# Performance work log

Hardware: AMD Instinct MI355X
Metric: run time of the kernel (lower is better)

## Reference

```python
"""One inference step of a streaming hybrid encoder trunk (GLA linear attention + gated short convolution in parallel branches with sigmoid merge gates, SwiGLU channel mixer, RMSNorm pre-norm, adaLN conditioning).

Inputs:
  x_prompt   (BATCH, SEQ, D_MODEL)          first SEQ frames of BATCH new streams (positions 0..SEQ-1)
  x_sample   (DEC_BATCH, DEC_SEQ, D_MODEL)  next DEC_SEQ frames of DEC_BATCH running streams (positions PAST_LEN..)
  c_prompt   (BATCH, D_MODEL)               per-sequence conditioning vectors, prompt group
  c_sample   (DEC_BATCH, D_MODEL)           per-sequence conditioning vectors, sample group
  state_gla  (DEPTH, DEC_BATCH, GLA_HEADS, GLA_DK, GLA_DV)  carried GLA matrix state of the sample streams
  cache_conv (DEPTH, DEC_BATCH, CONV_W-1, CONV_DIM)        last 2 conv-input rows of the sample streams
  weights    stacked with a leading DEPTH axis (final norm gain (D_MODEL,))

Returns the tuple
  (y_prompt       (BATCH, SEQ, D_MODEL),
   y_sample       (DEC_BATCH, DEC_SEQ, D_MODEL),
   state_gla_p    (DEPTH, BATCH, GLA_HEADS, GLA_DK, GLA_DV)      GLA state after the prompt frames,
   cache_conv_p   (DEPTH, BATCH, CONV_W-1, CONV_DIM)             last 2 conv-input rows of the prompt,
   state_gla_s    (DEPTH, DEC_BATCH, GLA_HEADS, GLA_DK, GLA_DV)  updated GLA state of the sample streams,
   cache_conv_s   (DEPTH, DEC_BATCH, CONV_W-1, CONV_DIM))        updated conv buffer of the sample streams
"""
import jax, jax.numpy as jnp
from jax import lax
import numpy as np

D_MODEL = 1024
BATCH = 4
SEQ = 4096
DEPTH = 1
DEC_BATCH = 16
DEC_SEQ = 32

CHUNK = 64
GLA_HEADS = 4
GLA_DK = 128
GLA_DV = 256
GLA_KEY = GLA_HEADS * GLA_DK
GLA_VAL = GLA_HEADS * GLA_DV
GLA_RANK = 16
GLA_TAU = 16.0
CONV_DIM = D_MODEL
CONV_W = 3
D_FF = -(-8 * D_MODEL // (3 * 256)) * 256
N_MOD = 6
EPS = 1e-6
IN_SIZES = (GLA_KEY, GLA_KEY, GLA_VAL, GLA_VAL, GLA_RANK, CONV_DIM, CONV_DIM, CONV_DIM, D_MODEL, D_MODEL)
IN_DIM = sum(IN_SIZES)


def rmsnorm(x, g):
    xf = x.astype(jnp.float32)
    xf = xf * lax.rsqrt(jnp.mean(xf * xf, axis=-1, keepdims=True) + EPS)
    return (xf * g.astype(jnp.float32)).astype(x.dtype)


def gla_recurrence(q, k, v, la, S0):
    '''Per-token gated linear attention S_t = diag(a_t) S_{t-1} + k_t^T v_t, o_t = q_t S_t,
    evaluated block-wise (blocks of min(CHUNK, L) frames) with exact per-token causality.
    q, k, la: (B, L, H, DK) f32; v: (B, L, H, DV) f32; S0: (B, H, DK, DV) f32.'''
    Bn, L = q.shape[0], q.shape[1]
    blk = min(CHUNK, L)
    n = L // blk

    def to_blocks(t):
        return jnp.moveaxis(t.reshape((Bn, n, blk) + t.shape[2:]), 1, 0)

    mask = jnp.tril(jnp.ones((blk, blk), bool))[None, :, :, None, None]

    def step(S, inp):
        qb, kb, vb, lb = inp
        bcum = jnp.cumsum(lb, axis=1)
        diff = bcum[:, :, None] - bcum[:, None]
        decay = jnp.exp(jnp.where(mask, diff, -jnp.inf))
        scores = jnp.einsum('bihd,bjhd,bijhd->bhij', qb, kb, decay)
        o = (jnp.einsum('bhij,bjhv->bihv', scores, vb)
             + jnp.einsum('bihd,bhdv->bihv', qb * jnp.exp(bcum), S))
        blast = bcum[:, -1]
        S = (jnp.exp(blast)[..., None] * S
             + jnp.einsum('bjhd,bjhv->bhdv', kb * jnp.exp(blast[:, None] - bcum), vb))
        return S, o

    S, o = lax.scan(step, S0, (to_blocks(q), to_blocks(k), to_blocks(v), to_blocks(la)))
    o = jnp.moveaxis(o, 0, 1).reshape(Bn, L, GLA_HEADS, GLA_DV)
    return S, o


def causal_conv(u, prev, conv_w, conv_b):
    '''Depthwise width-3 causal convolution over positions; prev holds the 2 preceding input rows.'''
    L = u.shape[1]
    up = jnp.concatenate([prev.astype(u.dtype), u], axis=1)
    y = up[:, 0:L] * conv_w[0] + up[:, 1:L + 1] * conv_w[1] + up[:, 2:L + 2] * conv_w[2] + conv_b
    return y, up[:, L:]


def token_mixer(h, S0, conv_prev, w_in, w_alpha, b_alpha, gla_norm_g, w_gla_out, conv_w, conv_b, w_conv_out, w_o):
    Bn, L, _ = h.shape
    z = h @ w_in
    q, k, v, g, a, cb, cc, ch, ga, gb = jnp.split(z, list(np.cumsum(IN_SIZES)[:-1]), axis=-1)
    q = q.reshape(Bn, L, GLA_HEADS, GLA_DK).astype(jnp.float32) * (GLA_DK ** -0.5)
    k = k.reshape(Bn, L, GLA_HEADS, GLA_DK).astype(jnp.float32)
    v = v.reshape(Bn, L, GLA_HEADS, GLA_DV).astype(jnp.float32)
    la = jax.nn.log_sigmoid((a @ w_alpha + b_alpha).astype(jnp.float32)) / GLA_TAU
    la = la.reshape(Bn, L, GLA_HEADS, GLA_DK)
    S_new, o = gla_recurrence(q, k, v, la, S0.astype(jnp.float32))
    o = o * lax.rsqrt(jnp.mean(o * o, axis=-1, keepdims=True) + EPS) * gla_norm_g.astype(jnp.float32)
    o = o.reshape(Bn, L, GLA_VAL).astype(h.dtype) * jax.nn.silu(g)
    y_a = o @ w_gla_out
    conv, new_buf = causal_conv(cc * ch, conv_prev, conv_w, conv_b)
    y_b = (cb * conv) @ w_conv_out
    merged = jax.nn.sigmoid(ga) * y_a + jax.nn.sigmoid(gb) * y_b
    return merged @ w_o, S_new, new_buf


def layer(x, c, S0, conv_prev, p):
    (w_mod, b_mod, norm1_g, w_in, w_alpha, b_alpha, gla_norm_g, w_gla_out,
     conv_w, conv_b, w_conv_out, w_o, norm2_g, w_ffn_in, w_ffn_out) = p
    mod = (c @ w_mod + b_mod)[:, None, :]
    sh1, sc1, g1, sh2, sc2, g2 = jnp.split(mod, N_MOD, axis=-1)
    h = rmsnorm(x, norm1_g) * (1 + sc1) + sh1
    m, S_new, buf = token_mixer(h, S0, conv_prev, w_in, w_alpha, b_alpha, gla_norm_g, w_gla_out,
                                conv_w, conv_b, w_conv_out, w_o)
    x = x + g1 * m
    h = rmsnorm(x, norm2_g) * (1 + sc2) + sh2
    gt, upv = jnp.split(h @ w_ffn_in, 2, axis=-1)
    x = x + g2 * ((jax.nn.silu(gt) * upv) @ w_ffn_out)
    return x, S_new, buf


def setup_inputs(seed: int = 0) -> dict:
    key = jax.random.key(seed)
    ks = jax.random.split(key, 24)
    f32 = jnp.float32
    D = D_MODEL

    def nrm(k, shape, scale):
        return jax.random.normal(k, shape, f32) * scale

    return {
        'x_prompt': nrm(ks[0], (BATCH, SEQ, D), 1.0),
        'x_sample': nrm(ks[1], (DEC_BATCH, DEC_SEQ, D), 1.0),
        'c_prompt': nrm(ks[2], (BATCH, D), 1.0),
        'c_sample': nrm(ks[3], (DEC_BATCH, D), 1.0),
        'state_gla': nrm(ks[4], (DEPTH, DEC_BATCH, GLA_HEADS, GLA_DK, GLA_DV), 0.5),
        'cache_conv': nrm(ks[5], (DEPTH, DEC_BATCH, CONV_W - 1, CONV_DIM), 1.0),
        'w_mod': nrm(ks[6], (DEPTH, D, N_MOD * D), 0.5 * D ** -0.5),
        'b_mod': nrm(ks[7], (DEPTH, N_MOD * D), 0.02),
        'norm1_g': 1.0 + nrm(ks[8], (DEPTH, D), 0.02),
        'w_in': nrm(ks[9], (DEPTH, D, IN_DIM), D ** -0.5),
        'w_alpha': nrm(ks[10], (DEPTH, GLA_RANK, GLA_KEY), GLA_RANK ** -0.5),
        'b_alpha': nrm(ks[11], (DEPTH, GLA_KEY), 0.02),
        'gla_norm_g': 1.0 + nrm(ks[12], (DEPTH, GLA_DV), 0.02),
        'w_gla_out': nrm(ks[13], (DEPTH, GLA_VAL, D), GLA_VAL ** -0.5),
        'conv_w': nrm(ks[14], (DEPTH, CONV_W, CONV_DIM), CONV_W ** -0.5),
        'conv_b': nrm(ks[15], (DEPTH, CONV_DIM), 0.02),
        'w_conv_out': nrm(ks[16], (DEPTH, CONV_DIM, D), CONV_DIM ** -0.5),
        'w_o': nrm(ks[17], (DEPTH, D, D), D ** -0.5),
        'norm2_g': 1.0 + nrm(ks[18], (DEPTH, D), 0.02),
        'w_ffn_in': nrm(ks[19], (DEPTH, D, 2 * D_FF), D ** -0.5),
        'w_ffn_out': nrm(ks[20], (DEPTH, D_FF, D), D_FF ** -0.5),
        'norm_f_g': 1.0 + nrm(ks[21], (D,), 0.02),
    }


def reference(x_prompt, x_sample, c_prompt, c_sample, state_gla, cache_conv, w_mod, b_mod, norm1_g,
              w_in, w_alpha, b_alpha, gla_norm_g, w_gla_out, conv_w, conv_b, w_conv_out, w_o,
              norm2_g, w_ffn_in, w_ffn_out, norm_f_g):
    Bp = x_prompt.shape[0]
    yp, ys = x_prompt, x_sample
    sp_list, cp_list, ss_list, cs_list = [], [], [], []
    for l in range(DEPTH):
        p = (w_mod[l], b_mod[l], norm1_g[l], w_in[l], w_alpha[l], b_alpha[l], gla_norm_g[l],
             w_gla_out[l], conv_w[l], conv_b[l], w_conv_out[l], w_o[l], norm2_g[l],
             w_ffn_in[l], w_ffn_out[l])
        S0_p = jnp.zeros((Bp, GLA_HEADS, GLA_DK, GLA_DV), jnp.float32)
        buf0_p = jnp.zeros((Bp, CONV_W - 1, CONV_DIM), x_prompt.dtype)
        yp, sp, cp = layer(yp, c_prompt, S0_p, buf0_p, p)
        ys, ss, cs = layer(ys, c_sample, state_gla[l], cache_conv[l], p)
        sp_list.append(sp)
        cp_list.append(cp)
        ss_list.append(ss)
        cs_list.append(cs)
    y_prompt = rmsnorm(yp, norm_f_g)
    y_sample = rmsnorm(ys, norm_f_g)
    state_gla_p = jnp.stack(sp_list)
    cache_conv_p = jnp.stack(cp_list)
    state_gla_s = jnp.stack(ss_list)
    cache_conv_s = jnp.stack(cs_list)
    return (y_prompt, y_sample, state_gla_p, cache_conv_p, state_gla_s, cache_conv_s)
```

## Files before the change

kernel.hip:

```cpp
#include <hip/hip_runtime.h>
#include <hip/hip_cooperative_groups.h>
#include <cstdio>
#include <cstdint>
namespace cg = cooperative_groups;

#define LAS __attribute__((address_space(3)))
typedef unsigned short bf16_t;
typedef short bf16x8 __attribute__((ext_vector_type(8)));
typedef float f32x4 __attribute__((ext_vector_type(4)));
typedef float f32x16 __attribute__((ext_vector_type(16)));
typedef unsigned u32x4 __attribute__((ext_vector_type(4)));
typedef unsigned u32x2 __attribute__((ext_vector_type(2)));

constexpr int DM = 1024, MP = 16384, MTOT = 16896, NMODROW = 20, NMOD = 6144;
constexpr int NIN = 8448;
constexpr int DFF = 2816;
constexpr int NSEG = 16, SEGCH = 4;
constexpr float EPS = 1e-6f;

constexpr size_t WS_WIN = 0;
constexpr size_t WS_WGC = WS_WIN + (size_t)NIN * 1024 * 2;
constexpr size_t WS_WO  = WS_WGC + (size_t)2 * 1024 * 1024 * 2;
constexpr size_t WS_WF1 = WS_WO + (size_t)1024 * 1024 * 2;
constexpr size_t WS_WF2 = WS_WF1 + (size_t)5632 * 1024 * 2;
// ... 259 lines not shown
            for (int m = 0; m < 4; ++m) { bf16_t* rowp = O + (size_t)(row0 + ai * 128 + m * 16) * DFF + ch0;
#pragma unroll
                for (int bj = 0; bj < 2; ++bj) { const f32x4 gt = acc[ai][bj][m][0], up = acc[ai][bj][m][1]; float a[4];
#pragma unroll
                    for (int j = 0; j < 4; ++j) a[j] = gt[j] * up[j] / (1.0f + __expf(-gt[j]));
                    u32x2 w; w.x = cvt_pk_bf16(a[0], a[1]); w.y = cvt_pk_bf16(a[2], a[3]); *(u32x2*)(rowp + bj * 64) = w; } }
    }
};

__device__ __forceinline__ int pairrow(int idx, int n) { const int tp = idx >> 7, w = idx & 127; return 256 * tp + 32 * (w >> 4) + 8 * ((w >> 2) & 3) + 4 * n + (w & 3); }
__device__ __forceinline__ int map_win(int c) {
    if (c < 3072) return c;
    if (c < 3088) return 6144 + (c - 3072);
    if (c < 4112) return 3072 + (c - 3088);
    if (c < 5136) return 4096 + pairrow(c - 4112, 0);
    if (c < 6160) return 4096 + pairrow(c - 5136, 1);
    if (c < 7184) return 6400 + pairrow(c - 6160, 0);
    return 6400 + pairrow(c - 7184, 1);
}
__device__ __forceinline__ void xpose_tile(LAS unsigned char* lds, const float* src, int Nsrc, int k0, int c0, bf16_t* dst, int dpitch, int mapid) {
    const int tid = threadIdx.x;
    LAS bf16_t* T = (LAS bf16_t*)lds;
#pragma unroll
    for (int i = 0; i < 2; ++i) { const int kr = (tid >> 4) + 32 * i, c4 = (tid & 15) * 4, c = c0 + c4;
        f32x4 v = (f32x4){0.f, 0.f, 0.f, 0.f}; if (c < Nsrc) v = *(const f32x4*)(src + (size_t)(k0 + kr) * Nsrc + c);
#pragma unroll
        for (int j = 0; j < 4; ++j) T[(c4 + j) * 72 + kr] = f2bf(v[j]); }
    __syncthreads();
    { const int cc = tid >> 3, part = tid & 7, c = c0 + cc;
      if (c < Nsrc) { int R = c; if (mapid == 1) R = map_win(c); else if (mapid == 2) R = c < DFF ? pairrow(c, 0) : pairrow(c - DFF, 1);
          *(u32x4*)(dst + (size_t)R * dpitch + k0 + part * 8) = *(const LAS u32x4*)(T + cc * 72 + part * 8); } }
    __syncthreads();
}
__device__ void phase0(const Params& P, LAS unsigned char* lds) {
    const int tid = threadIdx.x, G = gridDim.x;
    unsigned char* ws = P.ws;
    { u32x4* z = (u32x4*)(ws + WS_WIN + (size_t)6160 * 2048); const int n16 = 240 * 2048 / 16;
      for (int i = blockIdx.x * 512 + tid; i < n16; i += G * 512) z[i] = (u32x4){0u, 0u, 0u, 0u}; }
    for (int task = blockIdx.x; task < 5136; task += G) {
        if (task < 2064) { const int kt = task / 129, ct = task % 129; xpose_tile(lds, P.in[9], 8208, kt * 64, ct * 64, (bf16_t*)(ws + WS_WIN), 1024, 1); }
        else if (task < 2320) { const int t = task - 2064; xpose_tile(lds, P.in[13], 1024, (t >> 4) * 64, (t & 15) * 64, (bf16_t*)(ws + WS_WGC), 1024, 0); }
        else if (task < 2576) { const int t = task - 2320; xpose_tile(lds, P.in[16], 1024, (t >> 4) * 64, (t & 15) * 64, (bf16_t*)(ws + WS_WGC) + (size_t)1024 * 1024, 1024, 0); }
        else if (task < 2832) { const int t = task - 2576; xpose_tile(lds, P.in[17], 1024, (t >> 4) * 64, (t & 15) * 64, (bf16_t*)(ws + WS_WO), 1024, 0); }
        else if (task < 4240) { const int t = task - 2832; xpose_tile(lds, P.in[19], 5632, (t / 88) * 64, (t % 88) * 64, (bf16_t*)(ws + WS_WF1), 1024, 2); }
        else if (task < 4944) { const int t = task - 4240; xpose_tile(lds, P.in[20], 1024, (t >> 4) * 64, (t & 15) * 64, (bf16_t*)(ws + WS_WF2), DFF, 0); }
        else {
            const int n0 = (task - 4944) * 32;
            LAS float* CL = (LAS float*)lds; LAS float* RED = (LAS float*)(lds + 81920);
            for (int idx = tid; idx < 20480; idx += 512) { const int r = idx >> 10, k = idx & 1023; CL[idx] = r < 4 ? P.in[2][r * 1024 + k] : P.in[3][(r - 4) * 1024 + k]; }
            __syncthreads();
            const int col = tid & 31, ks = tid >> 5; float a[20];
#pragma unroll
            for (int r = 0; r < 20; ++r) a[r] = 0.f;
            const float* wp = P.in[6] + (size_t)(ks * 64) * NMOD + n0 + col;
            for (int kk = 0; kk < 64; ++kk) { const float w = wp[(size_t)kk * NMOD]; const int k = ks * 64 + kk;
#pragma unroll
                for (int r = 0; r < 20; ++r) a[r] += CL[r * 1024 + k] * w; }
#pragma unroll
            for (int r = 0; r < 20; ++r) RED[(ks * 20 + r) * 32 + col] = a[r];
            __syncthreads();
            for (int o = tid; o < 640; o += 512) { const int r = o >> 5, cc = o & 31; float s = P.in[7][n0 + cc];
                for (int q = 0; q < 16; ++q) s += RED[(q * 20 + r) * 32 + cc];
                ((float*)(ws + WS_MOD))[r * NMOD + n0 + cc] = s; }
            __syncthreads();
        }
    }
}

__device__ void phase_norm_mod(const float* x0, const float* x1, const float* gamma, const float* mod, int sh_off, int sc_off, bf16_t* H) {
    const int lane = threadIdx.x & 63, wid = threadIdx.x >> 6;
    for (int row = blockIdx.x * 8 + wid; row < MTOT; row += gridDim.x * 8) {
        const float* xp = row < MP ? x0 + (size_t)row * 1024 : x1 + (size_t)(row - MP) * 1024;
        f32x4 v[4]; float ss = 0.f;
#pragma unroll
        for (int i = 0; i < 2; ++i) { v[2 * i] = *(const f32x4*)(xp + i * 512 + lane * 8); v[2 * i + 1] = *(const f32x4*)(xp + i * 512 + lane * 8 + 4); }
#pragma unroll
        for (int i = 0; i < 4; ++i) ss += v[i][0] * v[i][0] + v[i][1] * v[i][1] + v[i][2] * v[i][2] + v[i][3] * v[i][3];
#pragma unroll
        for (int o = 32; o >= 1; o >>= 1) ss += __shfl_xor(ss, o);
        const float rstd = rsqrtf(ss * (1.0f / 1024.0f) + EPS);
        const float* mp = mod + (size_t)modrow_of(row) * NMOD;
#pragma unroll
        for (int i = 0; i < 2; ++i) { const int c = i * 512 + lane * 8; float o[8];
#pragma unroll
            for (int hlf = 0; hlf < 2; ++hlf) { const f32x4 g = *(const f32x4*)(gamma + c + 4 * hlf), sc = *(const f32x4*)(mp + sc_off + c + 4 * hlf), sh = *(const f32x4*)(mp + sh_off + c + 4 * hlf);
#pragma unroll
                for (int j = 0; j < 4; ++j) o[4 * hlf + j] = v[2 * i + hlf][j] * rstd * g[j] * (1.0f + sc[j]) + sh[j]; }
            u32x4 w; w.x = cvt_pk_bf16(o[0], o[1]); w.y = cvt_pk_bf16(o[2], o[3]); w.z = cvt_pk_bf16(o[4], o[5]); w.w = cvt_pk_bf16(o[6], o[7]);
            *(u32x4*)(H + (size_t)row * 1024 + c) = w; }
    }
}
__device__ void phase_final_norm(float* x, const float* gamma) {
    const int lane = threadIdx.x & 63, wid = threadIdx.x >> 6;
    for (int row = blockIdx.x * 8 + wid; row < MTOT; row += gridDim.x * 8) {
        float* xp = x + (size_t)row * 1024; f32x4 v[4]; float ss = 0.f;
#pragma unroll
        for (int i = 0; i < 4; ++i) v[i] = *(const f32x4*)(xp + i * 256 + lane * 4);
#pragma unroll
        for (int i = 0; i < 4; ++i) ss += v[i][0] * v[i][0] + v[i][1] * v[i][1] + v[i][2] * v[i][2] + v[i][3] * v[i][3];
#pragma unroll
        for (int o = 32; o >= 1; o >>= 1) ss += __shfl_xor(ss, o);
        const float rstd = rsqrtf(ss * (1.0f / 1024.0f) + EPS);
#pragma unroll
        for (int i = 0; i < 4; ++i) { const f32x4 g = *(const f32x4*)(gamma + i * 256 + lane * 4); *(f32x4*)(xp + i * 256 + lane * 4) = v[i] * rstd * g; }
    }
}

__device__ void conv_block(const Params& P, int blk) {
    const int tid = threadIdx.x, cgp = tid & 127, rg = tid >> 7, c0 = cgp * 8;
    const int row0 = blk * 64 + rg * 16;
    const bf16_t* zp = (const bf16_t*)(P.ws + Z_P); bf16_t* zcb = (bf16_t*)(P.ws + Z_CB);
    int seq0, seqlen; float* cache_out;
    if (row0 < MP) { seq0 = row0 & ~4095; seqlen = 4096; cache_out = P.out + O_CP + (size_t)(row0 >> 12) * 2048; }
    else { const int sb = (row0 - MP) >> 5; seq0 = MP + sb * 32; seqlen = 32; cache_out = P.out + O_CS + (size_t)sb * 2048; }
    float w0[8], w1[8], w2[8], bs[8], p1[8], p2[8];
#pragma unroll
    for (int j = 0; j < 8; ++j) { w0[j] = P.in[14][c0 + j]; w1[j] = P.in[14][1024 + c0 + j]; w2[j] = P.in[14][2048 + c0 + j]; bs[j] = P.in[15][c0 + j]; }
    if (row0 == seq0) {
        if (row0 < MP) {
#pragma unroll
            for (int j = 0; j < 8; ++j) { p1[j] = 0.f; p2[j] = 0.f; }
        } else { const float* cp = P.in[5] + (size_t)((row0 - MP) >> 5) * 2048 + c0;
#pragma unroll
            for (int j = 0; j < 8; ++j) { p2[j] = cp[j]; p1[j] = cp[1024 + j]; } }
    } else {
        const u32x4 a = *(const u32x4*)(zp + (size_t)(row0 - 1) * 1024 + c0), b = *(const u32x4*)(zp + (size_t)(row0 - 2) * 1024 + c0);
        p1[0] = bf_lo(a.x); p1[1] = bf_hi(a.x); p1[2] = bf_lo(a.y); p1[3] = bf_hi(a.y); p1[4] = bf_lo(a.z); p1[5] = bf_hi(a.z); p1[6] = bf_lo(a.w); p1[7] = bf_hi(a.w);
        p2[0] = bf_lo(b.x); p2[1] = bf_hi(b.x); p2[2] = bf_lo(b.y); p2[3] = bf_hi(b.y); p2[4] = bf_lo(b.z); p2[5] = bf_hi(b.z); p2[6] = bf_lo(b.w); p2[7] = bf_hi(b.w);
    }
    for (int i = 0; i < 16; ++i) { const int r = row0 + i;
        const u32x4 a = *(const u32x4*)(zp + (size_t)r * 1024 + c0), b = *(const u32x4*)(zcb + (size_t)r * 1024 + c0);
        float p0[8], cb[8], u[8];
        p0[0] = bf_lo(a.x); p0[1] = bf_hi(a.x); p0[2] = bf_lo(a.y); p0[3] = bf_hi(a.y); p0[4] = bf_lo(a.z); p0[5] = bf_hi(a.z); p0[6] = bf_lo(a.w); p0[7] = bf_hi(a.w);
        cb[0] = bf_lo(b.x); cb[1] = bf_hi(b.x); cb[2] = bf_lo(b.y); cb[3] = bf_hi(b.y); cb[4] = bf_lo(b.z); cb[5] = bf_hi(b.z); cb[6] = bf_lo(b.w); cb[7] = bf_hi(b.w);
#pragma unroll
        for (int j = 0; j < 8; ++j) u[j] = cb[j] * (p2[j] * w0[j] + p1[j] * w1[j] + p0[j] * w2[j] + bs[j]);
        u32x4 w; w.x = cvt_pk_bf16(u[0], u[1]); w.y = cvt_pk_bf16(u[2], u[3]); w.z = cvt_pk_bf16(u[4], u[5]); w.w = cvt_pk_bf16(u[6], u[7]);
        *(u32x4*)(zcb + (size_t)r * 1024 + c0) = w;
        const int pos = r - seq0;
        if (pos >= seqlen - 2) { float* co = cache_out + (size_t)(pos - (seqlen - 2)) * 1024 + c0;
            *(f32x4*)co = (f32x4){p0[0], p0[1], p0[2], p0[3]}; *(f32x4*)(co + 4) = (f32x4){p0[4], p0[5], p0[6], p0[7]}; }
#pragma unroll
        for (int j = 0; j < 8; ++j) { p2[j] = p1[j]; p1[j] = p0[j]; }
    }
}

constexpr int L_QE = 0, L_KE = 17408, L_KLT = 34816, L_VT = 53248, L_SC = 90112, L_AL = 99328, L_PSUM = 103424, L_EDEC = 105472, L_PART = 105984, L_LA = 108032, L_GN = 140800;
#define MFMA32(a, b, c) __builtin_amdgcn_mfma_f32_32x32x16_bf16(a, b, c, 0, 0, 0)

template <bool OUT>
__device__ void gla_walk(const Params& P, LAS unsigned char* lds, int h, int tok0, int nchunks, int nvalid, const float* Sinit, float* Sfinal, float* Dout) {
    const int tid = threadIdx.x, lane = tid & 63, w = __builtin_amdgcn_readfirstlane(tid >> 6), r = lane & 31, hh = lane >> 5;
    const int d = tid & 127, tq = tid >> 7;
    const bf16_t* zq = (const bf16_t*)(P.ws + Z_Q); const bf16_t* zk = (const bf16_t*)(P.ws + Z_K); const bf16_t* zv = (const bf16_t*)(P.ws + Z_V);
    bf16_t* zg = (bf16_t*)(P.ws + Z_G); const bf16_t* za = (const bf16_t*)(P.ws + Z_A);
    LAS bf16_t* QE = (LAS bf16_t*)(lds + L_QE); LAS bf16_t* KE = (LAS bf16_t*)(lds + L_KE); LAS bf16_t* KLT = (LAS bf16_t*)(lds + L_KLT);
    LAS bf16_t* VT = (LAS bf16_t*)(lds + L_VT); LAS bf16_t* SC = (LAS bf16_t*)(lds + L_SC);
    LAS float* AL = (LAS float*)(lds + L_AL); LAS float* PSUM = (LAS float*)(lds + L_PSUM); LAS float* EDEC = (LAS float*)(lds + L_EDEC); LAS float* PART = (LAS float*)(lds + L_PART); LAS float* LA = (LAS float*)(lds + L_LA); LAS float* GN = (LAS float*)(lds + L_GN);

    f32x16 S[4];
#pragma unroll
    for (int db = 0; db < 4; ++db)
#pragma unroll
        for (int g = 0; g < 16; ++g) S[db][g] = 0.f;
    if (Sinit) { const float* sp = Sinit + (size_t)(4 * hh) * 256 + 32 * w + r;
#pragma unroll
        for (int db = 0; db < 4; ++db)
#pragma unroll
            for (int q4 = 0; q4 < 4; ++q4) { const float* p = sp + (size_t)(32 * db + 8 * q4) * 256; asm volatile("" : "+v"(p));
                S[db][4 * q4 + 0] = p[0]; S[db][4 * q4 + 1] = p[256]; S[db][4 * q4 + 2] = p[512]; S[db][4 * q4 + 3] = p[768]; } }
    float wal[16];
#pragma unroll
    for (int q = 0; q < 16; ++q) wal[q] = P.in[10][q * 512 + h * 128 + d];
    const float bal = P.in[11][h * 128 + d];
    if (OUT && tid < 256) GN[tid] = P.in[12][tid];
    float dsum = 0.f;

    for (int ck = 0; ck < nchunks; ++ck, tok0 += 64) {
        { const int idx = tid * 2, t = idx >> 4, rr = idx & 15; unsigned two = 0u; if (t < nvalid) two = *(const unsigned*)(za + (size_t)(tok0 + t) * 256 + rr);
          AL[t * 16 + rr] = bf_lo(two); AL[t * 16 + rr + 1] = bf_hi(two); }
        { const int t = tid >> 3;
#pragma unroll
          for (int i = 0; i < 4; ++i) { const int v8 = (tid & 7) * 8 + 64 * i; u32x4 x = (u32x4){0u, 0u, 0u, 0u};
              if (t < nvalid) x = *(const u32x4*)(zv + (size_t)(tok0 + t) * 1024 + h * 256 + v8);
              VT[(v8 + 0) * 72 + t] = (bf16_t)(x.x & 0xffff); VT[(v8 + 1) * 72 + t] = (bf16_t)(x.x >> 16); VT[(v8 + 2) * 72 + t] = (bf16_t)(x.y & 0xffff); VT[(v8 + 3) * 72 + t] = (bf16_t)(x.y >> 16);
              VT[(v8 + 4) * 72 + t] = (bf16_t)(x.z & 0xffff); VT[(v8 + 5) * 72 + t] = (bf16_t)(x.z >> 16); VT[(v8 + 6) * 72 + t] = (bf16_t)(x.w & 0xffff); VT[(v8 + 7) * 72 + t] = (bf16_t)(x.w >> 16); } }
        __syncthreads();
        float run = 0.f;
#pragma unroll 4
        for (int tt = 0; tt < 16; ++tt) { const int t = 16 * tq + tt; float x = bal;
#pragma unroll
            for (int q = 0; q < 16; ++q) x += AL[t * 16 + q] * wal[q];
            float la = (fminf(x, 0.f) - __logf(1.0f + __expf(-fabsf(x)))) * (1.0f / 16.0f);
            if (t >= nvalid) la = 0.f;
            run += la; LA[t * 128 + d] = run; }
        PSUM[tq * 128 + d] = run;
        __syncthreads();
        float off = 0.f, blast = 0.f;
#pragma unroll
        for (int q = 0; q < 4; ++q) { const float ps = PSUM[q * 128 + d]; blast += ps; if (q < tq) off += ps; }
        if (tq == 0) { EDEC[d] = __expf(blast); dsum += blast; }
        { const bf16_t* kp = zk + (size_t)(tok0 + 16 * tq) * 512 + h * 128 + d; const bf16_t* qp = zq + (size_t)(tok0 + 16 * tq) * 512 + h * 128 + d;
#pragma unroll 1
          for (int t4 = 0; t4 < 16; t4 += 4) { float kk[4], qq[4], bb[4];
#pragma unroll
              for (int j = 0; j < 4; ++j) { const int t = 16 * tq + t4 + j; const bool ok = t < nvalid;
                  kk[j] = ok ? bf2f(kp[(size_t)(t4 + j) * 512]) : 0.f; qq[j] = (OUT && ok) ? bf2f(qp[(size_t)(t4 + j) * 512]) : 0.f; bb[j] = off + LA[t * 128 + d]; }
              *(LAS u32x2*)(KLT + d * 72 + 16 * tq + t4) = (u32x2){cvt_pk_bf16(kk[0] * __expf(blast - bb[0]), kk[1] * __expf(blast - bb[1])), cvt_pk_bf16(kk[2] * __expf(blast - bb[2]), kk[3] * __expf(blast - bb[3]))};
              if (OUT) {
#pragma unroll
                  for (int j = 0; j < 4; ++j) { const int t = 16 * tq + t4 + j;
                      QE[t * 136 + d] = f2bf(qq[j] * 0.08838834764831845f * __expf(bb[j])); KE[t * 136 + d] = f2bf(kk[j] * __expf(-bb[j])); } } } }
        __syncthreads();
        if (OUT) {
            if (w < 3) { const int jb = (w == 2) ? 1 : 0, ib = (w == 0) ? 0 : 1;
                f32x16 a = {0.f, 0.f, 0.f, 0.f, 0.f, 0.f, 0.f, 0.f, 0.f, 0.f, 0.f, 0.f, 0.f, 0.f, 0.f, 0.f};
#pragma unroll
                for (int ks = 0; ks < 8; ++ks) { const bf16x8 A = *(const LAS bf16x8*)(KE + (32 * jb + r) * 136 + 16 * ks + 8 * hh), B = *(const LAS bf16x8*)(QE + (32 * ib + r) * 136 + 16 * ks + 8 * hh);
                    a = MFMA32(A, B, a); }
                const int i = 32 * ib + r;
#pragma unroll
                for (int g = 0; g < 4; ++g) { const int j0 = 32 * jb + 8 * g + 4 * hh; float e[4];
#pragma unroll
                    for (int q = 0; q < 4; ++q) e[q] = (j0 + q <= i) ? a[4 * g + q] : 0.f;
                    *(LAS u32x2*)(SC + i * 72 + j0) = (u32x2){cvt_pk_bf16(e[0], e[1]), cvt_pk_bf16(e[2], e[3])}; }
            } else if (w == 3) {
#pragma unroll
                for (int g = 0; g < 4; ++g) *(LAS u32x2*)(SC + r * 72 + 32 + 8 * g + 4 * hh) = (u32x2){0u, 0u};
            }
            __syncthreads();
        }
        bf16x8 vf[4];
#pragma unroll
        for (int ks = 0; ks < 4; ++ks) vf[ks] = *(const LAS bf16x8*)(VT + (32 * w + r) * 72 + 16 * ks + 8 * hh);
        f32x16 oT[2];
        if (OUT) {
#pragma unroll
            for (int ib = 0; ib < 2; ++ib)
#pragma unroll
                for (int g = 0; g < 16; ++g) oT[ib][g] = 0.f;
#pragma unroll
            for (int db = 0; db < 4; ++db)
#pragma unroll
                for (int s = 0; s < 2; ++s) {
                    u32x4 ap; ap.x = cvt_pk_bf16(S[db][8 * s + 0], S[db][8 * s + 1]); ap.y = cvt_pk_bf16(S[db][8 * s + 2], S[db][8 * s + 3]);
                    ap.z = cvt_pk_bf16(S[db][8 * s + 4], S[db][8 * s + 5]); ap.w = cvt_pk_bf16(S[db][8 * s + 6], S[db][8 * s + 7]);
                    const bf16x8 A = __builtin_bit_cast(bf16x8, ap);
#pragma unroll
                    for (int ib = 0; ib < 2; ++ib) { const int i = 32 * ib + r;
                        const u32x2 lo = *(const LAS u32x2*)(QE + i * 136 + 32 * db + 16 * s + 4 * hh), hi = *(const LAS u32x2*)(QE + i * 136 + 32 * db + 16 * s + 8 + 4 * hh);
                        const u32x4 bp = (u32x4){lo.x, lo.y, hi.x, hi.y};
                        oT[ib] = MFMA32(A, __builtin_bit_cast(bf16x8, bp), oT[ib]); }
                    __builtin_amdgcn_sched_barrier(0); }
#pragma unroll
            for (int ks = 0; ks < 4; ++ks)
#pragma unroll
                for (int ib = 0; ib < 2; ++ib) { const bf16x8 B = *(const LAS bf16x8*)(SC + (32 * ib + r) * 72 + 16 * ks + 8 * hh); oT[ib] = MFMA32(vf[ks], B, oT[ib]); }
            __builtin_amdgcn_sched_barrier(0);
        }
#pragma unroll
        for (int db = 0; db < 4; ++db) {
#pragma unroll
            for (int g = 0; g < 4; ++g) { const f32x4 e = *(const LAS f32x4*)(EDEC + 32 * db + 8 * g + 4 * hh);
                S[db][4 * g + 0] *= e[0]; S[db][4 * g + 1] *= e[1]; S[db][4 * g + 2] *= e[2]; S[db][4 * g + 3] *= e[3]; }
#pragma unroll
            for (int ks = 0; ks < 4; ++ks) { const bf16x8 A = *(const LAS bf16x8*)(KLT + (32 * db + r) * 72 + 16 * ks + 8 * hh); S[db] = MFMA32(A, vf[ks], S[db]); }
            __builtin_amdgcn_sched_barrier(0);
        }
        if (OUT) {
#pragma unroll
            for (int ib = 0; ib < 2; ++ib) { float ss = 0.f;
#pragma unroll
                for (int g = 0; g < 16; ++g) ss += oT[ib][g] * oT[ib][g];
                ss += __shfl_xor(ss, 32);
                if (hh == 0) PART[w * 64 + 32 * ib + r] = ss; }
            __syncthreads();
#pragma unroll
            for (int ib = 0; ib < 2; ++ib) { const int t = 32 * ib + r; float tot = 0.f;
#pragma unroll
                for (int q = 0; q < 8; ++q) tot += PART[q * 64 + t];
                const float rstd = rsqrtf(tot * (1.0f / 256.0f) + EPS);
                if (t < nvalid) { bf16_t* gp = zg + (size_t)(tok0 + t) * 1024 + h * 256 + 32 * w + 4 * hh;
#pragma unroll
                    for (int g = 0; g < 4; ++g) { const u32x2 gg = *(const u32x2*)(gp + 8 * g); const f32x4 gn = *(const LAS f32x4*)(GN + 32 * w + 8 * g + 4 * hh);
                        const float g0 = bf_lo(gg.x), g1 = bf_hi(gg.x), g2 = bf_lo(gg.y), g3 = bf_hi(gg.y);
                        const float o0 = oT[ib][4 * g + 0] * rstd * gn[0] * g0 / (1.0f + __expf(-g0));
                        const float o1 = oT[ib][4 * g + 1] * rstd * gn[1] * g1 / (1.0f + __expf(-g1));
                        const float o2 = oT[ib][4 * g + 2] * rstd * gn[2] * g2 / (1.0f + __expf(-g2));
                        const float o3 = oT[ib][4 * g + 3] * rstd * gn[3] * g3 / (1.0f + __expf(-g3));
                        *(u32x2*)(gp + 8 * g) = (u32x2){cvt_pk_bf16(o0, o1), cvt_pk_bf16(o2, o3)}; } } }
        }
        __syncthreads();
    }
    if (Sfinal) { float* sp = Sfinal + (size_t)(4 * hh) * 256 + 32 * w + r;
#pragma unroll
        for (int db = 0; db < 4; ++db)
#pragma unroll
            for (int q4 = 0; q4 < 4; ++q4) { float* p = sp + (size_t)(32 * db + 8 * q4) * 256; asm volatile("" : "+v"(p));
                p[0] = S[db][4 * q4 + 0]; p[256] = S[db][4 * q4 + 1]; p[512] = S[db][4 * q4 + 2]; p[768] = S[db][4 * q4 + 3]; } }
    if (Dout && tq == 0) Dout[d] = __expf(dsum);
}


#define XB_TMO      128
#define XB_XCNT(j)  (256  + 64 * (j))
#define XB_XSUB(j)  (1280 + 64 * (j))
#define XB_XGEN(j)  (2304 + 64 * (j))
#define XB_TOP      3328
#define XB_TOPGEN   3392
#define XCD_BAR_WORDS 3456
#define XB_SPIN_CAP (1u << 22)
__device__ __forceinline__ unsigned xb_ld(unsigned* p)              { return __hip_atomic_load(p, __ATOMIC_RELAXED, __HIP_MEMORY_SCOPE_AGENT); }
__device__ __forceinline__ unsigned xb_add(unsigned* p, unsigned v) { return __hip_atomic_fetch_add(p, v, __ATOMIC_RELAXED, __HIP_MEMORY_SCOPE_AGENT); }
__device__ __forceinline__ unsigned xb_xcc_id() { return (unsigned)__builtin_amdgcn_s_getreg((3 << 11) | 20) & 0xFu; }
#define XB_SPIN(cond, bar) do { unsigned _sp = 0; while (cond) { __builtin_amdgcn_s_sleep(1); \
    if ((++_sp & 255u) == 0u) { if (xb_ld(&(bar)[XB_TMO])) break; if (_sp > XB_SPIN_CAP) { atomicAdd(&(bar)[XB_TMO], 1u); break; } } } } while (0)
struct XcdBarrier { unsigned* bar; unsigned x; volatile LAS unsigned* st; };
__device__ __forceinline__ XcdBarrier xcd_barrier_post(unsigned* bar, volatile LAS unsigned* st) {
    XcdBarrier b; b.bar = bar; b.x = xb_xcc_id(); b.st = st;
    if (threadIdx.x == 0) (void)xb_add(&bar[XB_XCNT(b.x)], 1u);
    return b;
}
__device__ __forceinline__ void xcd_barrier_complete(unsigned* bar, unsigned x, unsigned& nloc, unsigned& nx) {
    const unsigned G = gridDim.x * gridDim.y * gridDim.z;
    unsigned sum, cnt, mine, sp = 0u;
    for (;;) {
        sum = 0u; cnt = 0u; mine = 0u;
#pragma unroll
        for (unsigned j = 0; j < 16; ++j) { const unsigned c = xb_ld(&bar[XB_XCNT(j)]); sum += c; cnt += (c > 0u) ? 1u : 0u; mine = (j == x) ? c : mine; }
        if (sum == G) break;
        __builtin_amdgcn_s_sleep(1);
        if ((++sp & 255u) == 0u) { if (xb_ld(&bar[XB_TMO])) break; if (sp > XB_SPIN_CAP) { atomicAdd(&bar[XB_TMO], 1u); break; } }
    }
    nloc = mine > 0u ? mine : 1u; nx = cnt > 0u ? cnt : 1u;
}
__device__ __forceinline__ void xcd_barrier(const XcdBarrier& b) {
    asm volatile("s_waitcnt vmcnt(0)" ::: "memory");
    __syncthreads();
    if (threadIdx.x == 0) {
        unsigned* bar = b.bar;
        __builtin_amdgcn_s_waitcnt(0);
        unsigned nloc = b.st[0], nx = b.st[1];
        if (nloc == 0u) { xcd_barrier_complete(bar, b.x, nloc, nx); b.st[0] = nloc; b.st[1] = nx; }
        const unsigned old = xb_add(&bar[XB_XSUB(b.x)], 1u);
        const unsigned gen = old / nloc;
        if (old + 1u == (gen + 1u) * nloc) {
            __builtin_amdgcn_fence(__ATOMIC_RELEASE, "agent");
            asm volatile("s_waitcnt vmcnt(0)" ::: "memory");
            const unsigned og = xb_add(&bar[XB_TOP], 1u);
            const unsigned tg = og / nx;
            if (og + 1u == (tg + 1u) * nx) xb_add(&bar[XB_TOPGEN], 1u);
            else XB_SPIN(xb_ld(&bar[XB_TOPGEN]) == tg, bar);
            __builtin_amdgcn_fence(__ATOMIC_ACQUIRE, "agent");
            xb_add(&bar[XB_XGEN(b.x)], 1u);
            asm volatile("s_waitcnt vmcnt(0)" ::: "memory");
        } else {
            XB_SPIN(xb_ld(&bar[XB_XGEN(b.x)]) == gen, bar);
            __builtin_amdgcn_fence(__ATOMIC_ACQUIRE, "agent");
            asm volatile("s_waitcnt vmcnt(0)" ::: "memory");
        }
    }
    __syncthreads();
}

__global__ void __launch_bounds__(512, 2) fwd_megakernel(Params P) {
    extern __shared__ __attribute__((aligned(16))) unsigned char lds_raw[];
    LAS unsigned char* lds = (LAS unsigned char*)lds_raw;
    cg::grid_group grid = cg::this_grid();
    const int G = gridDim.x, bid = blockIdx.x, tid = threadIdx.x;
    unsigned char* ws = P.ws;
    float* mod = (float*)(ws + WS_MOD);
    bf16_t* Hb = (bf16_t*)(ws + WS_H);
    bf16_t* Rg = (bf16_t*)P.out;
    bf16_t* Gg = Rg + (size_t)MTOT * 1024;
    volatile LAS unsigned* xst = (volatile LAS unsigned*)(lds + LDS_BYTES - 16);
    if (tid < 4) xst[tid] = 0u;
    __syncthreads();
    const XcdBarrier xbar = xcd_barrier_post((unsigned*)(ws + WS_BAR), xst);
    if (P.ws == nullptr) grid.sync();
#define GRID_SYNC() xcd_barrier(xbar)

#ifndef PHMASK
#define PHMASK 0xffff
#endif
#define PH(n) if ((PHMASK >> (n)) & 1)
    PH(0) phase0(P, lds);
    if (PROBE_P0) { __syncthreads(); phase0(P, lds); }
    for (int q = 0; q < PROBE_SYNC; ++q) GRID_SYNC();
    GRID_SYNC();
    PH(1) phase_norm_mod(P.in[0], P.in[1], P.in[8], mod, 0, 1024, Hb);
    if (PROBE_NORM) phase_norm_mod(P.in[0], P.in[1], P.in[8], mod, 0, 1024, Hb);
    GRID_SYNC();
    PH(2) { pg8::Gemm g{Hb, (const bf16_t*)(ws + WS_WIN), 1024}; pg8::Order S; S.init(66, 33, G, bid);
      EpiIn E{ws, Rg, Gg}; pg8::gemm_phase<EpiIn>(lds, g, S, E); if (PROBE_DUP) pg8::gemm_phase<EpiIn>(lds, g, S, E); }
    GRID_SYNC();
    if (PROBE_GLA1) for (int it = bid; it < 240; it += G) { const int bh = it / 15, seg = it % 15, b = bh >> 2, h = bh & 3;
            gla_walk<false>(P, lds, h, b * 4096 + seg * (SEGCH * 64), SEGCH, 64, nullptr, (float*)(ws + SEG_STATE) + (size_t)(bh * 16 + seg) * 32768, (float*)(ws + SEG_DEC) + (size_t)(bh * 16 + seg) * 128); }
    PH(3) for (int it = bid; it < 304; it += G) {
        if (it < 240) { const int bh = it / 15, seg = it % 15, b = bh >> 2, h = bh & 3;
            gla_walk<false>(P, lds, h, b * 4096 + seg * (SEGCH * 64), SEGCH, 64, nullptr, (float*)(ws + SEG_STATE) + (size_t)(bh * 16 + seg) * 32768, (float*)(ws + SEG_DEC) + (size_t)(bh * 16 + seg) * 128);
        } else { const int sbh = it - 240, sb = sbh >> 2, h = sbh & 3;
            gla_walk<true>(P, lds, h, MP + sb * 32, 1, 32, P.in[4] + (size_t)sbh * 32768, P.out + O_SS + (size_t)sbh * 32768, nullptr); }
    }
    PH(4) for (int blk = bid; blk < 264; blk += G) conv_block(P, blk);
    GRID_SYNC();
    for (int e4 = bid * 512 + tid; e4 < 16 * 8192; e4 += G * 512) { const int bh = e4 >> 13, idx = (e4 & 8191) * 4, dd = idx >> 8;
        f32x4 s = (f32x4){0.f, 0.f, 0.f, 0.f};
        for (int seg = 0; seg < 15; ++seg) { float* lp = (float*)(ws + SEG_STATE) + (size_t)(bh * 16 + seg) * 32768 + idx;
            const float dc = ((const float*)(ws + SEG_DEC))[(bh * 16 + seg) * 128 + dd];
            s = s * dc + *(const f32x4*)lp; *(f32x4*)lp = s; } }
    GRID_SYNC();
    PH(5) for (int it = bid; it < 256; it += G) { const int bh = it >> 4, seg = it & 15, b = bh >> 2, h = bh & 3;
        gla_walk<true>(P, lds, h, b * 4096 + seg * (SEGCH * 64), SEGCH, 64, seg ? (const float*)(ws + SEG_STATE) + (size_t)(bh * 16 + seg - 1) * 32768 : nullptr,
                       seg == 15 ? P.out + O_SP + (size_t)bh * 32768 : nullptr, nullptr); }
    GRID_SYNC();
    PH(6) { pg8::Gemm g{(const bf16_t*)(ws + Z_G), (const bf16_t*)(ws + WS_WGC), 1024}; pg8::Order S; S.init(66, 4, G, bid, 1, 66, 4);
      EpiMerge E{Rg, Gg, (bf16_t*)(ws + Z_V)}; pg8::gemm_phase<EpiMerge>(lds, g, S, E); if (PROBE_DUP) pg8::gemm_phase<EpiMerge>(lds, g, S, E); }
    GRID_SYNC();
    PH(7) { pg8::Gemm g{(const bf16_t*)(ws + Z_V), (const bf16_t*)(ws + WS_WO), 1024}; pg8::Order S; S.init(66, 4, G, bid);
      EpiRes E{P.in[0], P.in[1], P.out, mod + 2048}; pg8::gemm_phase<EpiRes>(lds, g, S, E); if (PROBE_DUP) pg8::gemm_phase<EpiRes>(lds, g, S, E); }
    GRID_SYNC();
    PH(8) phase_norm_mod(P.out, P.out + (size_t)MP * 1024, P.in[18], mod, 3072, 4096, Hb);
    GRID_SYNC();
    PH(9) { pg8::Gemm g{Hb, (const bf16_t*)(ws + WS_WF1), 1024}; pg8::Order S; S.init(66, 22, G, bid);
      EpiAct E{(bf16_t*)(ws + WS_Z)}; pg8::gemm_phase<EpiAct>(lds, g, S, E); if (PROBE_DUP) pg8::gemm_phase<EpiAct>(lds, g, S, E); }
    GRID_SYNC();
    PH(10) { pg8::Gemm g{(const bf16_t*)(ws + WS_Z), (const bf16_t*)(ws + WS_WF2), DFF}; pg8::Order S; S.init(66, 4, G, bid);
      EpiRes E{P.out, P.out + (size_t)MP * 1024, P.out, mod + 5120}; pg8::gemm_phase<EpiRes>(lds, g, S, E); }
    GRID_SYNC();
    PH(11) phase_final_norm(P.out, P.in[21]);
}

extern "C" void kernel_launch(void* const* d_in, const int* in_sizes, int n_in, void* d_out, int out_size, void* d_ws, size_t ws_size, hipStream_t stream) {
    static int grid_blocks = 0;
    if (grid_blocks == 0) {
        if (n_in != 22 || ws_size < WS_END) { fprintf(stderr, "kernel_launch: unexpected n_in %d / ws %zu (need %zu)\n", n_in, ws_size, (size_t)WS_END); grid_blocks = -1; return; }
        int dev = 0, cus = 0, per_cu = 0;
        hipGetDevice(&dev); hipDeviceGetAttribute(&cus, hipDeviceAttributeMultiprocessorCount, dev);
        if (hipFuncSetAttribute((const void*)fwd_megakernel, hipFuncAttributeMaxDynamicSharedMemorySize, LDS_BYTES) != hipSuccess) { fprintf(stderr, "kernel_launch: hipFuncSetAttribute failed\n"); grid_blocks = -1; return; }
        hipOccupancyMaxActiveBlocksPerMultiprocessor(&per_cu, (const void*)fwd_megakernel, 512, LDS_BYTES);
        (void)hipGetLastError();
        if (per_cu < 1) per_cu = 1;
        grid_blocks = cus;
        fprintf(stderr, "kernel_launch: cus %d per_cu %d grid %d\n", cus, per_cu, grid_blocks);
    }
    if (grid_blocks < 0) return;
    if (hipMemsetAsync((char*)d_ws + WS_BAR, 0, 16384, stream) != hipSuccess) { fprintf(stderr, "kernel_launch: memset failed\n"); return; }
    Params p{};
    for (int i = 0; i < 22; ++i) p.in[i] = (const float*)d_in[i];
    p.out = (float*)d_out; p.ws = (unsigned char*)d_ws;
    void* args[] = {&p};
    hipError_t e = hipLaunchCooperativeKernel((const void*)fwd_megakernel, dim3(grid_blocks), dim3(512), args, LDS_BYTES, stream);
    if (e != hipSuccess) fprintf(stderr, "cooperative launch failed: %s (grid %d)\n", hipGetErrorString(e), grid_blocks);
}
```

Baseline: 1.159 ms.

## Split sample-row GEMM tiles into split-K small tiles in output GEMM phases

The 512 decode rows are removed from the large-tile GEMM schedule in the merge, output-projection and FFN-down phases (66 to 64 row tiles). They are instead computed as 32x64 tiles, with K split across 8 waves and reduced through LDS, and each phase applies its own epilogue (gate merge, residual plus gate). This is meant to avoid wasting two mostly-idle 256-row tiles on the small sample group and to spread that work over more blocks. The cost is extra epilogue code, duplicated math that must match the originals, and added syncthreads per tile.

```diff
diff --git a/kernel.hip b/kernel.hip
--- a/kernel.hip
+++ b/kernel.hip
@@ -585,6 +585,29 @@
 }
 
 
+__device__ __forceinline__ f32x4 small_tile(LAS unsigned char* lds, const bf16_t* A, const bf16_t* Bt, int K, int row0, int col0) {
+    const int tid = threadIdx.x, lane = tid & 63, w = __builtin_amdgcn_readfirstlane(tid >> 6), r = lane & 31, hh = lane >> 5;
+    const int ksl = K >> 3;
+    const bf16_t* ap = A + (size_t)(row0 + r) * K + w * ksl + 8 * hh;
+    const bf16_t* b0 = Bt + (size_t)(col0 + r) * K + w * ksl + 8 * hh; const bf16_t* b1 = b0 + (size_t)32 * K;
+    f32x16 c0, c1;
+#pragma unroll
+    for (int g = 0; g < 16; ++g) { c0[g] = 0.f; c1[g] = 0.f; }
+    const int nks = ksl >> 4;
+#pragma unroll 2
+    for (int ks = 0; ks < nks; ++ks) { const bf16x8 a = *(const bf16x8*)(ap + 16 * ks), x = *(const bf16x8*)(b0 + 16 * ks), y = *(const bf16x8*)(b1 + 16 * ks);
+        c0 = MFMA32(a, x, c0); c1 = MFMA32(a, y, c1); }
+    LAS float* RED = (LAS float*)lds;
+#pragma unroll
+    for (int g = 0; g < 16; ++g) { const int row = (g & 3) + 8 * (g >> 2) + 4 * hh; RED[(w * 32 + row) * 64 + r] = c0[g]; RED[(w * 32 + row) * 64 + 32 + r] = c1[g]; }
+    __syncthreads();
+    const int row = tid >> 4, c4 = (tid & 15) * 4; f32x4 sum = (f32x4){0.f, 0.f, 0.f, 0.f};
+#pragma unroll
+    for (int q = 0; q < 8; ++q) sum += *(const LAS f32x4*)(RED + (q * 32 + row) * 64 + c4);
+    __syncthreads();
+    return sum;
+}
+
 #define XB_TMO      128
 #define XB_XCNT(j)  (256  + 64 * (j))
 #define XB_XSUB(j)  (1280 + 64 * (j))
@@ -697,19 +720,38 @@
         gla_walk<true>(P, lds, h, b * 4096 + seg * (SEGCH * 64), SEGCH, 64, seg ? (const float*)(ws + SEG_STATE) + (size_t)(bh * 16 + seg - 1) * 32768 : nullptr,
                        seg == 15 ? P.out + O_SP + (size_t)bh * 32768 : nullptr, nullptr); }
     GRID_SYNC();
-    PH(6) { pg8::Gemm g{(const bf16_t*)(ws + Z_G), (const bf16_t*)(ws + WS_WGC), 1024}; pg8::Order S; S.init(66, 4, G, bid, 1, 66, 4);
-      EpiMerge E{Rg, Gg, (bf16_t*)(ws + Z_V)}; pg8::gemm_phase<EpiMerge>(lds, g, S, E); if (PROBE_DUP) pg8::gemm_phase<EpiMerge>(lds, g, S, E); }
-    GRID_SYNC();
-    PH(7) { pg8::Gemm g{(const bf16_t*)(ws + Z_V), (const bf16_t*)(ws + WS_WO), 1024}; pg8::Order S; S.init(66, 4, G, bid);
-      EpiRes E{P.in[0], P.in[1], P.out, mod + 2048}; pg8::gemm_phase<EpiRes>(lds, g, S, E); if (PROBE_DUP) pg8::gemm_phase<EpiRes>(lds, g, S, E); }
+    PH(6) { pg8::Gemm g{(const bf16_t*)(ws + Z_G), (const bf16_t*)(ws + WS_WGC), 1024}; pg8::Order S; S.init(64, 4, G, bid, 1, 66, 4);
+      EpiMerge E{Rg, Gg, (bf16_t*)(ws + Z_V)}; pg8::gemm_phase<EpiMerge>(lds, g, S, E); if (PROBE_DUP) pg8::gemm_phase<EpiMerge>(lds, g, S, E);
+      for (int tl = bid; tl < 256; tl += G) { const int row0 = MP + (tl >> 4) * 32, col0 = (tl & 15) * 64;
+          const f32x4 ya = small_tile(lds, (const bf16_t*)(ws + Z_G), (const bf16_t*)(ws + WS_WGC), 1024, row0, col0);
+          const f32x4 yb = small_tile(lds, (const bf16_t*)(ws + Z_CB), (const bf16_t*)(ws + WS_WGC) + (size_t)1024 * 1024, 1024, row0, col0);
+          const size_t o = (size_t)(row0 + (tid >> 4)) * 1024 + col0 + (tid & 15) * 4;
+          const u32x2 rr = *(const u32x2*)(Rg + o), gg = *(const u32x2*)(Gg + o);
+          const float m0 = bf_lo(gg.x) * (bf_lo(rr.x) * ya[0] + yb[0]), m1 = bf_hi(gg.x) * (bf_hi(rr.x) * ya[1] + yb[1]);
+          const float m2 = bf_lo(gg.y) * (bf_lo(rr.y) * ya[2] + yb[2]), m3 = bf_hi(gg.y) * (bf_hi(rr.y) * ya[3] + yb[3]);
+          *(u32x2*)((bf16_t*)(ws + Z_V) + o) = (u32x2){cvt_pk_bf16(m0, m1), cvt_pk_bf16(m2, m3)}; } }
+    GRID_SYNC();
+    PH(7) { pg8::Gemm g{(const bf16_t*)(ws + Z_V), (const bf16_t*)(ws + WS_WO), 1024}; pg8::Order S; S.init(64, 4, G, bid);
+      EpiRes E{P.in[0], P.in[1], P.out, mod + 2048}; pg8::gemm_phase<EpiRes>(lds, g, S, E); if (PROBE_DUP) pg8::gemm_phase<EpiRes>(lds, g, S, E);
+      for (int tl = bid; tl < 256; tl += G) { const int row0 = MP + (tl >> 4) * 32, col0 = (tl & 15) * 64;
+          const f32x4 a = small_tile(lds, (const bf16_t*)(ws + Z_V), (const bf16_t*)(ws + WS_WO), 1024, row0, col0);
+          const int row = row0 + (tid >> 4), col = col0 + (tid & 15) * 4;
+          const f32x4 xb = *(const f32x4*)(P.in[1] + (size_t)(row - MP) * 1024 + col), gt = *(const f32x4*)(mod + 2048 + (size_t)modrow_of(row) * NMOD + col);
+          *(f32x4*)(P.out + (size_t)row * 1024 + col) = xb + gt * a; } }
     GRID_SYNC();
     PH(8) phase_norm_mod(P.out, P.out + (size_t)MP * 1024, P.in[18], mod, 3072, 4096, Hb);
     GRID_SYNC();
     PH(9) { pg8::Gemm g{Hb, (const bf16_t*)(ws + WS_WF1), 1024}; pg8::Order S; S.init(66, 22, G, bid);
       EpiAct E{(bf16_t*)(ws + WS_Z)}; pg8::gemm_phase<EpiAct>(lds, g, S, E); if (PROBE_DUP) pg8::gemm_phase<EpiAct>(lds, g, S, E); }
     GRID_SYNC();
-    PH(10) { pg8::Gemm g{(const bf16_t*)(ws + WS_Z), (const bf16_t*)(ws + WS_WF2), DFF}; pg8::Order S; S.init(66, 4, G, bid);
-      EpiRes E{P.out, P.out + (size_t)MP * 1024, P.out, mod + 5120}; pg8::gemm_phase<EpiRes>(lds, g, S, E); }
+    PH(10) { pg8::Gemm g{(const bf16_t*)(ws + WS_Z), (const bf16_t*)(ws + WS_WF2), DFF}; pg8::Order S; S.init(64, 4, G, bid);
+      EpiRes E{P.out, P.out + (size_t)MP * 1024, P.out, mod + 5120}; pg8::gemm_phase<EpiRes>(lds, g, S, E);
+      for (int tl = bid; tl < 256; tl += G) { const int row0 = MP + (tl >> 4) * 32, col0 = (tl & 15) * 64;
+          const f32x4 a = small_tile(lds, (const bf16_t*)(ws + WS_Z), (const bf16_t*)(ws + WS_WF2), DFF, row0, col0);
+          const int row = row0 + (tid >> 4), col = col0 + (tid & 15) * 4;
+          float* op = P.out + (size_t)row * 1024 + col;
+          const f32x4 xb = *(const f32x4*)op, gt = *(const f32x4*)(mod + 5120 + (size_t)modrow_of(row) * NMOD + col);
+          *(f32x4*)op = xb + gt * a; } }
     GRID_SYNC();
     PH(11) phase_final_norm(P.out, P.in[21]);
 }
```

Measured after the change: 1.074 ms. -7.4%, faster.
